# Kernel optimization log

Hardware: AMD Instinct MI355X
Metric: run time of the kernel (lower is better)

## Reference

```python
import math
import jax
import jax.numpy as jnp
from jax import lax

D_MODEL = 1024
BATCH = 2
SEQ = 8192
DEPTH = 2

GRID_W = 64
CTX_LEN = 256

F32 = jnp.float32
NORM_EPS = 1e-6

DN_ALPHA = (2.0 * DEPTH) ** 0.25
DN_BETA = (8.0 * DEPTH) ** -0.25

MLA_HEADS = 8
MLA_NOPE = 64
MLA_ROPE = 32
MLA_V = 64
MLA_Q_LORA = 384
MLA_KV_LORA = 256
MLA_SCALE = (MLA_NOPE + MLA_ROPE) ** -0.5
ROPE_BASE = 10000.0
Q_BLOCK = 128

S5_WIDTH = 512
S5_GROUP = 16
S5_GROUPS = S5_WIDTH // S5_GROUP
S5_STATE = 64
S5_DT_MIN = 1e-3
S5_DT_MAX = 1e-1

EVEN_IN = MLA_Q_LORA + MLA_KV_LORA + MLA_ROPE + S5_WIDTH
EVEN_MIX = MLA_HEADS * MLA_V + S5_WIDTH

HG_HEADS = 8
HG_DK = 128
HG_DV = D_MODEL // HG_HEADS
HG_WIDTH = HG_HEADS * HG_DK
HG_VWIDTH = HG_HEADS * HG_DV
HG_IN = 3 * HG_WIDTH + 2 * HG_VWIDTH
HG_CHUNK = 64

FFN_HIDDEN = 2816
CONV_WIDTH = 3

N_EVEN = (DEPTH + 1) // 2
N_ODD = DEPTH // 2


def _layer_norm(x, g, b):
    xf = x.astype(F32)
    mu = jnp.mean(xf, -1, keepdims=True)
    var = jnp.mean(jnp.square(xf - mu), -1, keepdims=True)
    y = (xf - mu) * lax.rsqrt(var + NORM_EPS)
    return (y * g.astype(F32) + b.astype(F32)).astype(x.dtype)


def _rms_norm(x, g):
    xf = x.astype(F32)
    y = xf * lax.rsqrt(jnp.mean(jnp.square(xf), -1, keepdims=True) + NORM_EPS)
    return (y * g.astype(F32)).astype(x.dtype)


def _axial_rope_tables(length):
    rows = length // GRID_W
    row = jnp.repeat(jnp.arange(rows, dtype=F32), GRID_W)
    col = jnp.tile(jnp.arange(GRID_W, dtype=F32), rows)
    n_freq = MLA_ROPE // 4
    inv = ROPE_BASE ** (-jnp.arange(n_freq, dtype=F32) / n_freq)
    ar = row[:, None] * inv
    ac = col[:, None] * inv
    ang = jnp.concatenate([ar, ar, ac, ac], axis=-1)
    return jnp.cos(ang), jnp.sin(ang)


def _rope(x, cos, sin):
    xs = x.reshape(x.shape[:-1] + (2, 2, MLA_ROPE // 4))
    rot = jnp.stack([-xs[..., 1, :], xs[..., 0, :]], axis=-2).reshape(x.shape)
    return (x * cos + rot * sin).astype(x.dtype)


def _mla_qkv(cq, ckv, kr, q_norm, w_uq, kv_norm, w_ukv, rope):
    b, l = cq.shape[:2]
    q = (_rms_norm(cq, q_norm) @ w_uq).reshape(b, l, MLA_HEADS, MLA_NOPE + MLA_ROPE)
    kv = (_rms_norm(ckv, kv_norm) @ w_ukv).reshape(b, l, MLA_HEADS, MLA_NOPE + MLA_V)
    q_nope, q_rope = q[..., :MLA_NOPE], q[..., MLA_NOPE:]
    k_nope, v = kv[..., :MLA_NOPE], kv[..., MLA_NOPE:]
    if rope is not None:
        cos, sin = rope
        q_rope = _rope(q_rope, cos[:, None], sin[:, None])
        kr = _rope(kr, cos, sin)
    q = jnp.concatenate([q_nope, q_rope], -1)
    k = jnp.concatenate([k_nope, jnp.broadcast_to(kr[:, :, None, :], (b, l, MLA_HEADS, MLA_ROPE))], -1)
    return q, k, v


def _softmax_attend(q, k, v):
    s = jnp.einsum('bqhd,bkhd->bhqk', q, k, preferred_element_type=F32) * MLA_SCALE
    p = jax.nn.softmax(s, axis=-1).astype(v.dtype)
    return jnp.einsum('bhqk,bkhd->bqhd', p, v)


def _blocked_attend(q, k, v):
    b, l, h, d = q.shape
    qb = q.reshape(b, l // Q_BLOCK, Q_BLOCK, h, d).transpose(1, 0, 2, 3, 4)
    ob = lax.map(lambda qq: _softmax_attend(qq, k, v), qb)
    return ob.transpose(1, 0, 2, 3, 4).reshape(b, l, h, v.shape[-1])


def _s5_discretize(lam_re, lam_im, log_dt, b_re, b_im):
    lam_re, lam_im = lam_re.astype(F32), lam_im.astype(F32)
    dt = jnp.exp(log_dt.astype(F32))[:, None]
    mag = jnp.exp(lam_re * dt)
    lb_re = mag * jnp.cos(lam_im * dt)
    lb_im = mag * jnp.sin(lam_im * dt)
    den = lam_re * lam_re + lam_im * lam_im
    nr = lb_re - 1.0
    fr = (nr * lam_re + lb_im * lam_im) / den
    fi = (lb_im * lam_re - nr * lam_im) / den
    b_re, b_im = b_re.astype(F32), b_im.astype(F32)
    bb_re = fr[..., None] * b_re - fi[..., None] * b_im
    bb_im = fr[..., None] * b_im + fi[..., None] * b_re
    return lb_re, lb_im, bb_re, bb_im


def _s5_combine(e1, e2):
    a1r, a1i, b1r, b1i = e1
    a2r, a2i, b2r, b2i = e2
    return (a2r * a1r - a2i * a1i,
            a2r * a1i + a2i * a1r,
            a2r * b1r - a2i * b1i + b2r,
            a2r * b1i + a2i * b1r + b2i)


def _s5_states(u, lb_re, lb_im, bb_re, bb_im, h0):
    x_re = jnp.einsum('blgp,gnp->blgn', u, bb_re)
    x_im = jnp.einsum('blgp,gnp->blgn', u, bb_im)
    if h0 is not None:
        h_re, h_im = h0
        x_re = x_re.at[:, 0].add(lb_re * h_re - lb_im * h_im)
        x_im = x_im.at[:, 0].add(lb_re * h_im + lb_im * h_re)
    a_re = jnp.broadcast_to(lb_re, x_re.shape)
    a_im = jnp.broadcast_to(lb_im, x_im.shape)
    _, _, s_re, s_im = lax.associative_scan(_s5_combine, (a_re, a_im, x_re, x_im), axis=1)
    return s_re, s_im


def _s5_bidirectional(u, disc, c_re, c_im, h0s, need_out):
    y = None
    finals = []
    for d in range(2):
        ud = u if d == 0 else jnp.flip(u, 1)
        s_re, s_im = _s5_states(ud, *disc[d], None if h0s is None else h0s[d])
        finals.append((s_re[:, -1], s_im[:, -1]))
        if need_out:
            yd = (jnp.einsum('blgn,gpn->blgp', s_re, c_re[d].astype(F32))
                  - jnp.einsum('blgn,gpn->blgp', s_im, c_im[d].astype(F32)))
            yd = yd if d == 0 else jnp.flip(yd, 1)
            y = yd if y is None else y + yd
    return y, finals


def _even_mixer(u_ctx, u_lat, w_in, q_norm, w_uq, kv_norm, w_ukv, lam_re, lam_im, log_dt,
                b_re, b_im, c_re, c_im, d_skip, w_glu, w_out, need_ctx):
    cuts = [MLA_Q_LORA, MLA_Q_LORA + MLA_KV_LORA, MLA_Q_LORA + MLA_KV_LORA + MLA_ROPE]
    cq_c, ckv_c, kr_c, s_c = jnp.split(u_ctx @ w_in, cuts, axis=-1)
    cq_l, ckv_l, kr_l, s_l = jnp.split(u_lat @ w_in, cuts, axis=-1)
    b, l = u_lat.shape[:2]
    lc = u_ctx.shape[1]
    rope = _axial_rope_tables(l)
    q_c, k_c, v_c = _mla_qkv(cq_c, ckv_c, kr_c, q_norm, w_uq, kv_norm, w_ukv, None)
    q_l, k_l, v_l = _mla_qkv(cq_l, ckv_l, kr_l, q_norm, w_uq, kv_norm, w_ukv, rope)
    k_all = jnp.concatenate([k_c, k_l], axis=1)
    v_all = jnp.concatenate([v_c, v_l], axis=1)
    att_l = _blocked_attend(q_l, k_all, v_all).reshape(b, l, MLA_HEADS * MLA_V)
    disc = [_s5_discretize(lam_re[d], lam_im[d], log_dt[d], b_re[d], b_im[d]) for d in range(2)]
    us_c = s_c.astype(F32).reshape(b, lc, S5_GROUPS, S5_GROUP)
    us_l = s_l.astype(F32).reshape(b, l, S5_GROUPS, S5_GROUP)
    ys_c, fin_c = _s5_bidirectional(us_c, disc, c_re, c_im, None, need_ctx)
    ys_l, _ = _s5_bidirectional(us_l, disc, c_re, c_im, fin_c, True)
    d_g = d_skip.astype(F32).reshape(S5_GROUPS, S5_GROUP)

    def s5_out(y, us):
        z = (y + d_g * us).reshape(us.shape[0], us.shape[1], S5_WIDTH)
        z = jax.nn.gelu(z).astype(u_lat.dtype)
        return z * jax.nn.sigmoid(z @ w_glu)

    y_lat = jnp.concatenate([att_l, s5_out(ys_l, us_l)], -1) @ w_out
    y_ctx = None
    if need_ctx:
        att_c = _softmax_attend(q_c, k_c, v_c).reshape(b, lc, MLA_HEADS * MLA_V)
        y_ctx = jnp.concatenate([att_c, s5_out(ys_c, us_c)], -1) @ w_out
    return y_ctx, y_lat


def _hgrn_chunk_scan(q, k, v, logf, s0):
    b, l, h, _ = q.shape
    nc = l // HG_CHUNK

    def to_chunks(t):
        return t.reshape(b, nc, HG_CHUNK, h, t.shape[-1]).transpose(1, 0, 3, 2, 4)

    tri = jnp.tril(jnp.ones((HG_CHUNK, HG_CHUNK), dtype=bool))[:, :, None]

    def step(state, xs):
        qc, kc, vc, gc = xs
        cum = jnp.cumsum(gc, axis=-2)
        last = cum[..., -1:, :]
        dec = jnp.exp(jnp.where(tri, cum[..., :, None, :] - cum[..., None, :, :], -jnp.inf))
        scores = jnp.einsum('bhtk,bhsk,bhtsk->bhts', qc, kc, dec)
        o = (jnp.einsum('bhts,bhsv->bhtv', scores, vc)
             + jnp.einsum('bhtk,bhkv->bhtv', qc * jnp.exp(cum), state))
        state = (jnp.exp(last)[..., 0, :, None] * state
                 + jnp.einsum('bhsk,bhsv->bhkv', kc * jnp.exp(last - cum), vc))
        return state, o

    s_fin, o = lax.scan(step, s0, (to_chunks(q), to_chunks(k), to_chunks(v), to_chunks(logf)))
    o = o.transpose(1, 0, 3, 2, 4).reshape(b, l, h, v.shape[-1])
    return o, s_fin


def _hgrn_final_state(k, v, logf):
    tail = jnp.flip(jnp.cumsum(jnp.flip(logf, 1), axis=1), 1) - logf
    return jnp.einsum('blhk,blhv->bhkv', k * jnp.exp(tail), v)


def _odd_mixer(u_ctx, u_lat, w_in, lb, norm_g, w_out, need_ctx):
    cuts = [HG_WIDTH, 2 * HG_WIDTH, 3 * HG_WIDTH, 3 * HG_WIDTH + HG_VWIDTH]

    def prep(u):
        bb, ll = u.shape[:2]
        q, ff, fb, i, g = jnp.split(u @ w_in, cuts, axis=-1)
        heads = lambda t: t.astype(F32).reshape(bb, ll, HG_HEADS, -1)
        dirs = []
        for d, fpre in enumerate((ff, fb)):
            lbd = lb[d].reshape(HG_HEADS, HG_DK)
            f = lbd + (1.0 - lbd) * jax.nn.sigmoid(heads(fpre))
            dirs.append((1.0 - f, jnp.log(f)))
        return heads(q), heads(i), g, dirs

    q_c, v_c, g_c, dirs_c = prep(u_ctx)
    q_l, v_l, g_l, dirs_l = prep(u_lat)
    ident = lambda t: t
    flip = lambda t: jnp.flip(t, 1)
    o_c = None
    o_l = None
    for d in range(2):
        fl = ident if d == 0 else flip
        k_c, lf_c = dirs_c[d]
        k_l, lf_l = dirs_l[d]
        if need_ctx:
            s0 = jnp.zeros((u_ctx.shape[0], HG_HEADS, HG_DK, HG_DV), F32)
            oc, s_c = _hgrn_chunk_scan(fl(q_c), fl(k_c), fl(v_c), fl(lf_c), s0)
# ... rest of the reference not shown
```

## Files before the change

kernel.hip:

```cpp
#include <hip/hip_runtime.h>
#include <cstdio>
#include <cstdint>
#include <cmath>
namespace pg8 {
#define PG8_LAS __attribute__((address_space(3)))
typedef unsigned short bf16_t;
typedef short bf16x8 __attribute__((ext_vector_type(8)));
typedef float f32x4 __attribute__((ext_vector_type(4)));
typedef unsigned u32x4 __attribute__((ext_vector_type(4)));
constexpr int BM = 256, BK = 64, HALF = 128, HTB = HALF * BK * 2  , STAGE_BYTES = 8 * HTB, NXCD = 8, WGM = 8;

__host__ __device__ __forceinline__ int lds_byte(int r, int c) { const int st = (r >> 4) * 2 + (c >> 5), rr = r & 15, cc = c & 31, ob = rr * 64 + cc * 2; return st * 1024 + (ob ^ (((ob >> 9) & 1) << 5)); }
__host__ __device__ __forceinline__ void stage_rc(int b, int& R, int& C) { const int st = b / 1024, sb = b % 1024, swz = sb ^ (((sb >> 9) & 1) << 5); R = (st >> 1) * 16 + swz / 64; C = (st & 1) * 32 + (swz % 64) / 2; }
__host__ __device__ __forceinline__ int perm32(int rho) { const int n = rho >> 4, i = rho & 15; return 8 * (i >> 2) + 4 * n + (i & 3); }

struct Unit { int pm, pn; };
struct Gemm { const bf16_t* A; const bf16_t* Bt; int M, N, K, lda, ldb; };

struct StaticOrder {
    int nM, nN, nwg, G, c;
    __host__ __device__ void init(int M, int N, int G_, int c_) { nM = M / BM; nN = N / BM; nwg = nM * nN; G = G_; c = c_; }
    __host__ __device__ bool next(int i, Unit& u) const {
        const long L = (long)i * G + c; if (L >= nwg) return false;
        int wgid = (int)L; { const int q = nwg / NXCD, r = nwg % NXCD, xcd = wgid % NXCD, off = wgid / NXCD; wgid = (xcd < r ? xcd * (q + 1) : r * (q + 1) + (xcd - r) * q) + off; }
// ... 161 lines not shown
constexpr int EVEN_IN = 1184, EVEN_IN_PAD = 1280, CQKV_LD = 672;
constexpr int FFH = 2816, FFG = 1408;
constexpr int TQK = SEQ + CTXL;
constexpr float NORM_EPS = 1e-6f;
constexpr float DN_ALPHA = 1.41421356237f;
constexpr float QSCALE = 0.10206207261596577f * 1.4426950408889634f;

constexpr size_t MiB = 1u << 20;
constexpr size_t WS_CTL = 0, CTL_ZERO_BYTES = 1 * MiB;
constexpr size_t WS_MOD = 1 * MiB;
constexpr size_t WS_LBV = WS_MOD + 160 * 1024;
constexpr size_t WS_ROPE = WS_LBV + 16 * 1024;
constexpr size_t WS_HGINT = 2 * MiB, WS_HGOUTT = 12 * MiB, WS_F1T1 = 14 * MiB, WS_F2T1 = 25 * MiB;
constexpr size_t WS_A = 31 * MiB;
constexpr size_t WS_XC = 64 * MiB;
constexpr size_t WS_WIN0 = 66 * MiB, WS_WUQ = WS_WIN0 + 2560 * 1024, WS_WUKV = WS_WUQ + 768 * 1024, WS_WGLU = WS_WUKV + 512 * 1024,
                 WS_WOUT0 = WS_WGLU + 512 * 1024, WS_F1T0 = 72 * MiB + 512 * 1024, WS_F2T0 = WS_F1T0 + 11 * MiB;
constexpr size_t WS_R = 89 * MiB;
constexpr size_t WS_CQKV = WS_R;
constexpr size_t WS_UG = WS_R + 22 * MiB;
constexpr size_t WS_WF = WS_R + 39 * MiB;
constexpr size_t WS_WC = WS_R + 64 * MiB;
constexpr size_t WS_TOEP = WS_R + 80 * MiB;
constexpr size_t WS_T0 = WS_R + 82 * MiB;
constexpr size_t WS_A64 = WS_T0 + 128 * 1024;
constexpr size_t WS_FIN = WS_R + 83 * MiB;
constexpr size_t WS_SIN = WS_R + 92 * MiB;
constexpr size_t WS_Z = WS_R + 97 * MiB;
constexpr size_t WS_MIX = WS_R + 134 * MiB;
constexpr size_t WS_QB = WS_R + 39 * MiB;
constexpr size_t WS_KB = 31 * MiB;
constexpr size_t WS_VB = WS_R + 114 * MiB;
constexpr size_t WS_AB = WS_R;
constexpr size_t WS_GB = WS_R + 4 * MiB;
constexpr size_t WS_H = WS_R;
constexpr size_t WS_HG = WS_R + 91 * MiB;
constexpr size_t WS_QFFI = 66 * MiB;
constexpr size_t WS_G = 198 * MiB;
constexpr size_t WS_O = WS_A;
constexpr size_t WS_SLAB1 = WS_R;
constexpr size_t WS_SLAB2 = WS_R + 140 * MiB;
constexpr size_t WS_END = 256 * MiB;
static_assert(WS_F2T0 + 5632 * 1024 <= WS_R, "layer-0 weights");
static_assert(WS_MIX + (size_t)TT * 1024 * 2 <= WS_END && WS_G + (size_t)TT * 1024 * 2 <= WS_END && WS_HG + (size_t)TT * FFG * 2 <= WS_END, "ws map");
static_assert(WS_WF + 16 * MiB <= WS_WC && WS_QB + (size_t)16 * TQK * 96 * 2 <= WS_WC && WS_WC + 16 * MiB <= WS_TOEP && WS_TOEP + 2 * MiB <= WS_T0 && WS_T0 + MiB <= WS_FIN && WS_FIN + (size_t)32 * 264 * 256 * 4 <= WS_SIN && WS_SIN + (size_t)32 * 264 * 256 * 2 <= WS_Z && WS_Z + (size_t)TT * 512 * 2 <= WS_VB && WS_VB + (size_t)16 * TQK * 64 * 2 <= WS_MIX && WS_KB + (size_t)16 * TQK * 96 * 2 <= WS_XC, "ws map 2");

constexpr int CW_BAR = 4096;
constexpr int RING_OFF = 0, RING_BYTES = 131072;
constexpr int LDSCTL_OFF = RING_BYTES, MISC_OFF = LDSCTL_OFF + 320;
constexpr int LDS_BYTES = 147456;

#define GAS __attribute__((address_space(1)))
#define LAS __attribute__((address_space(3)))
typedef unsigned short bf16;
typedef unsigned v4u __attribute__((ext_vector_type(4)));
typedef unsigned v2u __attribute__((ext_vector_type(2)));
typedef float f32x4 __attribute__((ext_vector_type(4)));
typedef GAS unsigned gu32;
#define RLX_AGENT __ATOMIC_RELAXED, __HIP_MEMORY_SCOPE_AGENT
#define LDS_WAIT() asm volatile("s_waitcnt lgkmcnt(0)" ::: "memory")
__device__ __forceinline__ unsigned f2bf(float f) { unsigned u = __builtin_bit_cast(unsigned, f); return (u + 0x7fffu + ((u >> 16) & 1u)) >> 16; }
__device__ __forceinline__ unsigned pk2(float lo, float hi) { return f2bf(lo) | (f2bf(hi) << 16); }
__device__ __forceinline__ float bflo(unsigned w) { return __builtin_bit_cast(float, w << 16); }
__device__ __forceinline__ float bfhi(unsigned w) { return __builtin_bit_cast(float, w & 0xffff0000u); }
__device__ __forceinline__ float bf2f(bf16 h) { return __builtin_bit_cast(float, (unsigned)h << 16); }
__device__ __forceinline__ void unpack8(v4u w, float* x) { x[0] = bflo(w.x); x[1] = bfhi(w.x); x[2] = bflo(w.y); x[3] = bfhi(w.y); x[4] = bflo(w.z); x[5] = bfhi(w.z); x[6] = bflo(w.w); x[7] = bfhi(w.w); }
__device__ __forceinline__ v4u pack8(const float* x) { v4u w; w.x = pk2(x[0], x[1]); w.y = pk2(x[2], x[3]); w.z = pk2(x[4], x[5]); w.w = pk2(x[6], x[7]); return w; }
__device__ __forceinline__ float sigmoidf_(float x) { return 1.0f / (1.0f + __expf(-x)); }
__device__ __forceinline__ float siluf_(float x) { return x / (1.0f + __expf(-x)); }
__device__ __forceinline__ float gelu_tanh(float x) { const float u = 0.7978845608028654f * (x + 0.044715f * x * x * x); return 0.5f * x * (1.0f + tanhf(u)); }
__device__ __forceinline__ float wave_sum(float v) {
#pragma unroll
    for (int o = 1; o < 64; o <<= 1) v += __shfl_xor(v, o);
    return v;
}

#define XB_TMO      128
// ... 75 lines not shown
    const unsigned lo = __builtin_amdgcn_readfirstlane(p[0]), hi = __builtin_amdgcn_readfirstlane(p[1]);
    return (const float*)(((unsigned long long)hi << 32) | lo);
}
__device__ __forceinline__ unsigned char* ws_(const Frame& F) { return (unsigned char*)inp(F, 31); }
__device__ __forceinline__ float* out_(const Frame& F) { return (float*)inp(F, 32); }
__device__ __forceinline__ int modrow_of(int m) { return m < TL ? (m >> 13) : 2; }
__device__ __forceinline__ const float* xin_row(const Frame& F, int m) { return m < TL ? inp(F, 0) + (size_t)m * D : inp(F, 2) + (size_t)(m - TL) * D; }
__device__ __forceinline__ float* xres_row(const Frame& F, int m) { return m < TL ? out_(F) + (size_t)m * D : (float*)(ws_(F) + WS_XC) + (size_t)(m - TL) * D; }
__device__ __forceinline__ const float* modvec(const Frame& F, int layer, int mr, int part) { return (const float*)(ws_(F) + WS_MOD) + (size_t)(layer * 3 + mr) * 6144 + part * 1024; }

__device__ __forceinline__ void tr_item(const float* W, int ldw, int k0, int n0, bf16* dst, int dpitch, LAS float* scr, int lane) {
    { f32x4 v[8];
#pragma unroll
      for (int i = 0; i < 8; ++i) v[i] = *(const GAS f32x4*)(W + (size_t)(k0 + 8 * i + (lane >> 3)) * ldw + n0 + 4 * (lane & 7));
#pragma unroll
      for (int i = 0; i < 8; ++i) { LAS float* d = scr + (8 * i + (lane >> 3)) * 33 + 4 * (lane & 7); d[0] = v[i].x; d[1] = v[i].y; d[2] = v[i].z; d[3] = v[i].w; } }
    LDS_WAIT(); asm volatile("" ::: "memory");
    const int c = lane & 7;
#pragma unroll
    for (int j = 0; j < 4; ++j) { const int n = (lane >> 3) + 8 * j; const LAS float* s = scr + (8 * c) * 33 + n;
        v4u o; o.x = pk2(s[0 * 33], s[1 * 33]); o.y = pk2(s[2 * 33], s[3 * 33]); o.z = pk2(s[4 * 33], s[5 * 33]); o.w = pk2(s[6 * 33], s[7 * 33]);
        *(GAS v4u*)(dst + (size_t)n * dpitch + 8 * c) = o; }
    LDS_WAIT(); asm volatile("" ::: "memory");
}
__device__ __forceinline__ bool tr_plain(int& r, const float* W, int K, int N, bf16* WT, LAS float* scr, int lane) {
    const int nblk = N / 32, cnt = (K / 64) * nblk;
    if (r >= cnt) { r -= cnt; return false; }
    const int kb = r / nblk, nb = r % nblk;
    tr_item(W, N, 64 * kb, 32 * nb, WT + (size_t)(32 * nb) * K + 64 * kb, K, scr, lane); return true;
}
__device__ __forceinline__ bool tr_ffn1(int& r, const float* W, bf16* WT, LAS float* scr, int lane) {
    const int nblk = 5632 / 32, cnt = 16 * nblk;
    if (r >= cnt) { r -= cnt; return false; }
    const int kb = r / nblk, nb = r % nblk, n0 = 32 * nb, half = n0 / FFH, j = n0 % FFH, g = j / FFG, jj = j % FFG, drow = g * FFH + (jj >> 7) * 256 + half * 128 + (jj & 127);
    tr_item(W, 5632, 64 * kb, n0, WT + (size_t)drow * 1024 + 64 * kb, 1024, scr, lane); return true;
}
__device__ __forceinline__ void p0_prologue(Frame& F) {
    {
        LAS float* sv = (LAS float*)(F.lds + RING_OFF);
        LAS float* red = sv + 3072;
        for (int i = F.tid; i < 3072; i += 512) { const int r = i >> 10, k = i & 1023; const float cv = (r < 2) ? inp(F, 1)[r * 1024 + k] : inp(F, 3)[k]; sv[i] = cv / (1.0f + __expf(-cv)); }
        __syncthreads();
        for (int it = blockIdx.x; it < 192; it += F.G) {
            const int layer = it / 96, cg = it % 96, col = cg * 64 + F.lane, k0 = F.wave * 128;
            const float* w = inp(F, 4) + ((size_t)layer * 1024 + k0) * 6144 + col;
            float a0 = 0.f, a1 = 0.f, a2 = 0.f;
#pragma unroll 16
            for (int k = 0; k < 128; ++k) { const float wv = w[(size_t)k * 6144]; a0 += sv[k0 + k] * wv; a1 += sv[1024 + k0 + k] * wv; a2 += sv[2048 + k0 + k] * wv; }
            red[(F.wave * 3 + 0) * 64 + F.lane] = a0; red[(F.wave * 3 + 1) * 64 + F.lane] = a1; red[(F.wave * 3 + 2) * 64 + F.lane] = a2;
            __syncthreads();
            if (F.tid < 192) { const int r = F.tid >> 6, l = F.tid & 63; float s = inp(F, 5)[layer * 6144 + cg * 64 + l];
#pragma unroll
                for (int wv = 0; wv < 8; ++wv) s += red[(wv * 3 + r) * 64 + l];
                ((float*)(ws_(F) + WS_MOD))[(size_t)(layer * 3 + r) * 6144 + cg * 64 + l] = s; }
            __syncthreads();
        }
        __syncthreads();
    }
    {
        const int gt = F.vcu * 512 + F.tid, NT = F.G * 512;
        for (int i = gt; i < 2048; i += NT) { const int dir = i >> 10, c = i & 1023; const float l0 = inp(F, 28)[(0 * 2 + dir) * 1024 + c], l1 = inp(F, 28)[(1 * 2 + dir) * 1024 + c];
            ((float*)(ws_(F) + WS_LBV))[i] = 1.0f / (1.0f + expf(l0 - l1)); }
        for (int i = gt; i < 1024; i += NT) { const int pos = i >> 3, f = i & 7; const float inv = powf(10000.0f, -(float)f / 8.0f); const float ang = (float)pos * inv;
            ((float*)(ws_(F) + WS_ROPE))[2 * i] = cosf(ang); ((float*)(ws_(F) + WS_ROPE))[2 * i + 1] = sinf(ang); }
        for (int i = gt; i < 96 * 1024 / 8; i += NT) ((GAS v4u*)(ws_(F) + WS_WIN0 + (size_t)1184 * 1024 * 2))[i] = (v4u){0u, 0u, 0u, 0u};
    }
    {
// ... 75 lines not shown
#pragma unroll
                for (int j = 0; j < 8; ++j) ss += x[j] * x[j]; }
            const float sc = 1.f / sqrtf(wave_sum(ss) * (1.f / 384.f) + NORM_EPS);
            if (act) {
#pragma unroll
                for (int j = 0; j < 8; ++j) x[j] = x[j] * sc * inp(F, 13)[8 * F.lane + j];
                *(GAS v4u*)(row + 8 * F.lane) = pack8(x); }
        }
        {
            float x[8]; float ss = 0.f; const bool act = F.lane < 32;
            if (act) { unpack8(*(const GAS v4u*)(row + 384 + 8 * F.lane), x);
#pragma unroll
                for (int j = 0; j < 8; ++j) ss += x[j] * x[j]; }
            const float sc = 1.f / sqrtf(wave_sum(ss) * (1.f / 256.f) + NORM_EPS);
            if (act) {
#pragma unroll
                for (int j = 0; j < 8; ++j) x[j] = x[j] * sc * inp(F, 15)[8 * F.lane + j];
                *(GAS v4u*)(row + 384 + 8 * F.lane) = pack8(x); }
        }
        {
            const bool isctx = m >= TL; const int b = isctx ? ((m - TL) >> 8) : (m >> 13), t = isctx ? ((m - TL) & 255) : (m & 8191), tk = isctx ? t : CTXL + t;
            const int h = F.lane >> 3, i0 = (F.lane & 7) * 4;
            const v2u w = *(const GAS v2u*)(row + 640 + i0);
            float x[4] = {bflo(w.x), bfhi(w.x), bflo(w.y), bfhi(w.y)}, o[4];
#pragma unroll
            for (int j = 0; j < 4; ++j) { const float p = __shfl_xor(x[j], 2); const int idx = i0 + j, a = idx >> 4, half = (idx >> 3) & 1, f = idx & 7, pos = a ? (t & 63) : (t >> 6);
                const float cs = rope[2 * (pos * 8 + f)], sn = rope[2 * (pos * 8 + f) + 1];
                o[j] = isctx ? x[j] : (half ? x[j] * cs + p * sn : x[j] * cs - p * sn); }
            v2u ow; ow.x = pk2(o[0], o[1]); ow.y = pk2(o[2], o[3]);
            *(GAS v2u*)(Kb + ((size_t)(b * 8 + h) * TQK + tk) * 96 + 64 + i0) = ow;
        }
    }
}
__device__ __forceinline__ void ph_convfix(Frame& F, int nrows, int layer, int grp) {
    const int gw = F.vcu * NWAVES + F.wave, NGW = F.G * NWAVES;
    const bf16* AB = (const bf16*)(ws_(F) + WS_AB); const bf16* GB = (const bf16*)(ws_(F) + WS_GB); bf16* HG = (bf16*)(ws_(F) + WS_HG);
    const float* cw = inp(F, 9) + (size_t)layer * 3 * FFH + grp * FFG; const float* cb = inp(F, 10) + (size_t)layer * FFH + grp * FFG;
    const int nedge = (nrows / 64) * 2;
    for (int er = gw; er < nedge; er += NGW) {
        const int g64 = er >> 1, which = er & 1, m = 64 * g64 + (which ? 63 : 0);
        const bool isctx = m >= TL; const int t = isctx ? ((m - TL) & 255) : (m & 8191), len = isctx ? CTXL : SEQ;
        const bool hp = t > 0, hn = t < len - 1;
        const bf16* ac_ = AB + (size_t)(g64 * 4 + (which ? 3 : 0)) * FFG;
        const bf16* ap_ = which ? AB + (size_t)(g64 * 4 + 2) * FFG : AB + (size_t)((g64 - 1) * 4 + 3) * FFG;
        const bf16* an_ = which ? AB + (size_t)((g64 + 1) * 4 + 0) * FFG : AB + (size_t)(g64 * 4 + 1) * FFG;
        const bf16* gt_ = GB + (size_t)(g64 * 2 + which) * FFG;
#pragma unroll
        for (int ci = 0; ci < 3; ++ci) { const int ch = F.lane + 64 * ci; if (ch >= FFG / 8) break;
            const int j0 = 8 * ch; float ac[8], ap[8], an[8], gt[8], o[8];
            unpack8(*(const GAS v4u*)(ac_ + j0), ac); unpack8(*(const GAS v4u*)(gt_ + j0), gt);
            if (hp) unpack8(*(const GAS v4u*)(ap_ + j0), ap); else {
#pragma unroll
                for (int j = 0; j < 8; ++j) ap[j] = 0.f; }
            if (hn) unpack8(*(const GAS v4u*)(an_ + j0), an); else {
#pragma unroll
                for (int j = 0; j < 8; ++j) an[j] = 0.f; }
#pragma unroll
            for (int j = 0; j < 8; ++j) { const float cv = cb[j0 + j] + cw[j0 + j] * ap[j] + cw[FFH + j0 + j] * ac[j] + cw[2 * FFH + j0 + j] * an[j]; o[j] = siluf_(cv) * gt[j]; }
            *(GAS v4u*)(HG + (size_t)m * FFG + j0) = pack8(o);
        }
    }
}
__device__ __forceinline__ void ph_hg_gate(Frame& F) {
    const int gw = F.vcu * NWAVES + F.wave, NGW = F.G * NWAVES;
    bf16* O = (bf16*)(ws_(F) + WS_O); const bf16* G = (const bf16*)(ws_(F) + WS_G);
    const int c0 = 16 * F.lane; float ng[16];
#pragma unroll
    for (int j = 0; j < 16; ++j) ng[j] = inp(F, 29)[(c0 + j) & 127];
    for (int m = gw; m < TL; m += NGW) {
        float o[16], g[16]; unpack8(*(const GAS v4u*)(O + (size_t)m * D + c0), o); unpack8(*(const GAS v4u*)(O + (size_t)m * D + c0 + 8), o + 8);
        unpack8(*(const GAS v4u*)(G + (size_t)m * D + c0), g); unpack8(*(const GAS v4u*)(G + (size_t)m * D + c0 + 8), g + 8);
        float ss = 0.f;
#pragma unroll
        for (int j = 0; j < 16; ++j) ss += o[j] * o[j];
        ss += __shfl_xor(ss, 1); ss += __shfl_xor(ss, 2); ss += __shfl_xor(ss, 4);
        const float sc = 1.f / sqrtf(ss * (1.f / 128.f) + NORM_EPS);
#pragma unroll
        for (int j = 0; j < 16; ++j) o[j] = o[j] * sc * ng[j] * siluf_(g[j]);
        *(GAS v4u*)(O + (size_t)m * D + c0) = pack8(o); *(GAS v4u*)(O + (size_t)m * D + c0 + 8) = pack8(o + 8);
    }
}

typedef short bf16x8_t __attribute__((ext_vector_type(8)));
typedef float f32x16 __attribute__((ext_vector_type(16)));
__device__ __forceinline__ int crow(int r, int hi) { return (r & 3) + 8 * (r >> 2) + 4 * hi; }
constexpr int NCH = TT / 64;
__device__ __forceinline__ void p0_s5_tables(Frame& F) {
    LAS unsigned char* L = F.lds + RING_OFF;
    LAS double* lam = (LAS double*)L;
    LAS float* bb = (LAS float*)(L + 1024);
    LAS float* cc = (LAS float*)(L + 1024 + 8192);
    LAS float* pw = (LAS float*)(L + 1024 + 16384);
// ... 477 lines not shown
        if (row < TL) { float* xp = xl + (size_t)row * D + col; const f32x4 xo = *(const GAS f32x4*)xp; *(GAS f32x4*)xp = (first ? xo * DN_ALPHA : xo) + gv * v; }
        else { float* xp = xc + (size_t)(row - TL) * D + col; *(GAS f32x4*)xp = *(const GAS f32x4*)xp + gv * v; }
    }
};
struct FHgIn {
    bf16* qffi; bf16* g;
    __device__ __forceinline__ void operator()(int row, int col, f32x4 v0, f32x4 v1) const {
        v4u w; w.x = pg8::cvt_pk_bf16(v0[0], v0[1]); w.y = pg8::cvt_pk_bf16(v0[2], v0[3]); w.z = pg8::cvt_pk_bf16(v1[0], v1[1]); w.w = pg8::cvt_pk_bf16(v1[2], v1[3]);
        if (col < 4096) *(GAS v4u*)(qffi + (size_t)row * 4096 + col) = w; else *(GAS v4u*)(g + (size_t)row * D + (col - 4096)) = w;
    }
};
struct EpiConvGate {
    static constexpr bool PERM = true, AFTER_DRAIN = false;
    bf16* hg; bf16* ab; bf16* gb; const float* cw; const float* cb;
    __device__ __forceinline__ void operator()(const pg8::f32x4 (&acc)[2][2][4][2], const pg8::Unit& u, int wr, int wc, int fr, int fq) const {
        const int hc0 = 128 * u.pn + 32 * wc + 8 * fq;
#pragma unroll
        for (int ai = 0; ai < 2; ++ai) {
            const int rowbase = u.pm * 256 + 128 * ai + 64 * wr, g64 = rowbase >> 6;
#pragma unroll
            for (int n = 0; n < 2; ++n) {
                const int hc = hc0 + 4 * n;
                const f32x4 w0 = *(const GAS f32x4*)(cw + hc), w1 = *(const GAS f32x4*)(cw + FFH + hc), w2 = *(const GAS f32x4*)(cw + 2 * FFH + hc), b0 = *(const GAS f32x4*)(cb + hc);
                float out[4][4];
#pragma unroll
                for (int e = 0; e < 4; ++e) { float a[4], up[4], dn[4], l15[4], l0[4];
#pragma unroll
                    for (int m = 0; m < 4; ++m) { a[m] = acc[ai][0][m][n][e]; up[m] = __shfl_up(a[m], 1, 16); dn[m] = __shfl_down(a[m], 1, 16); l15[m] = __shfl(a[m], 15, 16); l0[m] = __shfl(a[m], 0, 16); }
#pragma unroll
                    for (int m = 0; m < 4; ++m) { const float prev = fr > 0 ? up[m] : (m > 0 ? l15[m > 0 ? m - 1 : 0] : 0.f), next = fr < 15 ? dn[m] : (m < 3 ? l0[m < 3 ? m + 1 : 3] : 0.f);
                        const float cv = b0[e] + w0[e] * prev + w1[e] * a[m] + w2[e] * next; out[m][e] = siluf_(cv) * acc[ai][1][m][n][e]; } }
#pragma unroll
                for (int m = 0; m < 4; ++m) { const int r64 = 16 * m + fr, row = rowbase + r64;
                    if (r64 != 0 && r64 != 63) { v2u w; w.x = pk2(out[m][0], out[m][1]); w.y = pk2(out[m][2], out[m][3]); *(GAS v2u*)(hg + (size_t)row * FFG + hc) = w; }
                    if (r64 <= 1 || r64 >= 62) { const int slot = r64 <= 1 ? r64 : r64 - 60; const f32x4 ra = acc[ai][0][m][n];
                        v2u w; w.x = pk2(ra[0], ra[1]); w.y = pk2(ra[2], ra[3]); *(GAS v2u*)(ab + (size_t)(g64 * 4 + slot) * FFG + hc) = w;
                        if (r64 == 0 || r64 == 63) { const f32x4 rg = acc[ai][1][m][n]; v2u wg; wg.x = pk2(rg[0], rg[1]); wg.y = pk2(rg[2], rg[3]); *(GAS v2u*)(gb + (size_t)(g64 * 2 + (r64 == 63 ? 1 : 0)) * FFG + hc) = wg; } }
                }
                __builtin_amdgcn_sched_barrier(0);
            }
        }
    }
};
template <class E> __device__ __forceinline__ void run_gemm_off(Frame& F, const bf16* A, int lda, const bf16* Bt, int ldb, int M, int N, int K, const E& e, int boff) {
    pg8::Gemm g{A, Bt, M, N, K, lda, ldb}; pg8::StaticOrder S; S.init(M, N, F.G, (int)((blockIdx.x + F.G - boff) % F.G));
    pg8::gemm_phase<E, pg8::StaticOrder, true, true>(F.lds + RING_OFF, g, S, e);
}
template <class E> __device__ __forceinline__ void run_gemm(Frame& F, const bf16* A, int lda, const bf16* Bt, int ldb, int M, int N, int K, const E& e) {
    pg8::Gemm g{A, Bt, M, N, K, lda, ldb}; pg8::StaticOrder S; S.init(M, N, F.G, (int)blockIdx.x);
    pg8::gemm_phase<E, pg8::StaticOrder, true, true>(F.lds + RING_OFF, g, S, e);
}

constexpr int NPH = 32;
struct Args { const float* in[31]; float* out; unsigned char* ws; int ph_lo, ph_hi; };
__global__ void __launch_bounds__(NWAVES * 64, 2) mk_fwd(Args args) {
    extern __shared__ __attribute__((aligned(16))) unsigned char lds[];
    Frame F;
    F.lds = (LAS unsigned char*)lds;
    F.tid = threadIdx.x; F.lane = F.tid & 63; F.wave = __builtin_amdgcn_readfirstlane(F.tid >> 6);
    F.G = gridDim.x; { const int bx = blockIdx.x; F.vcu = (F.G % 8 == 0) ? (bx % 8) * (F.G / 8) + bx / 8 : bx; }
    for (int u = F.tid; u < (LDS_BYTES - LDSCTL_OFF) / 4; u += NWAVES * 64) ((LAS unsigned*)(F.lds + LDSCTL_OFF))[u] = 0u;
    __syncthreads();
    if (F.tid == 0) {
#pragma unroll
        for (int i = 0; i < 31; ++i) ((LAS unsigned long long*)(F.lds + PTR_OFF))[i] = (unsigned long long)args.in[i];
        ((LAS unsigned long long*)(F.lds + PTR_OFF))[31] = (unsigned long long)args.ws; ((LAS unsigned long long*)(F.lds + PTR_OFF))[32] = (unsigned long long)args.out;
    }
    __syncthreads();
    const int lo = args.ph_lo, hi = args.ph_hi;
    const bool multi = (hi - lo) > 1;
    if (multi) (void)xcd_barrier_post((unsigned*)ws_(F) + CW_BAR, (volatile LAS unsigned*)(F.lds + MISC_OFF) + 8);
#ifndef ONLY_PHASE
#define ONLY_PHASE -1
#endif
#define WSP ws_(F)
#define MODP ((const float*)(ws_(F) + WS_MOD))
#define ABUF ((bf16*)(ws_(F) + WS_A))
#ifndef SKIP_PHASE
#define SKIP_PHASE -1
#endif
#define IN(k) ((ONLY_PHASE < 0 || ONLY_PHASE == (k)) && SKIP_PHASE != (k) && lo <= (k) && (k) < hi)
#define SEAM(k) do { if (IN(k) && IN((k) + 1)) { XcdBarrier bar_; bar_.bar = (unsigned*)ws_(F) + CW_BAR; bar_.x = xb_xcc_id(); bar_.st = (volatile LAS unsigned*)(F.lds + MISC_OFF) + 8; xcd_barrier(bar_); } asm volatile("" : "+v"(F.tid), "+v"(F.lane)); } while (0)
    int pk = 0;
#ifndef REPEAT_PHASE
#define REPEAT_PHASE -1
#endif
#define PHASE(...) do { if (IN(pk)) { __VA_ARGS__ } if (REPEAT_PHASE == pk && IN(pk)) { { XcdBarrier bar_; bar_.bar = (unsigned*)ws_(F) + CW_BAR; bar_.x = xb_xcc_id(); bar_.st = (volatile LAS unsigned*)(F.lds + MISC_OFF) + 8; xcd_barrier(bar_); } asm volatile("" : "+v"(F.tid), "+v"(F.lane)); { __VA_ARGS__ } } SEAM(pk); ++pk; } while (0)
    PHASE( p0_prologue(F); p0_s5_tables(F); );
    PHASE( ph_init_rows(F); );
    PHASE( pg8::Epi8<FInProj> e{{(bf16*)(WSP + WS_CQKV), (bf16*)(WSP + WS_UG)}}; run_gemm(F, ABUF, D, (const bf16*)(WSP + WS_WIN0), D, TT, EVEN_IN_PAD, D, e); );
    PHASE( ph_s5_finals(F); );
    PHASE( ph_s5_carry(F); );
    PHASE( ph_mla_norm(F); );
    PHASE(
        { pg8::Epi8<FQ> e{{(bf16*)(WSP + WS_QB), (const float*)(WSP + WS_ROPE)}}; run_gemm(F, (const bf16*)(WSP + WS_CQKV), CQKV_LD, (const bf16*)(WSP + WS_WUQ), 384, TT, 768, 384, e); }
        { pg8::Epi8<FKV> e{{(bf16*)(WSP + WS_KB), (bf16*)(WSP + WS_VB)}}; run_gemm(F, (const bf16*)(WSP + WS_CQKV) + 384, CQKV_LD, (const bf16*)(WSP + WS_WUKV), 256, TT, 1024, 256, e); }
    );
    PHASE( ph_s5_out(F); );
    PHASE( ph_attn(F); );
    PHASE( pg8::Epi8<FGlu> e{{(const bf16*)(WSP + WS_Z), (bf16*)(WSP + WS_MIX)}}; run_gemm(F, (const bf16*)(WSP + WS_Z), 512, (const bf16*)(WSP + WS_WGLU), 512, TT, 512, 512, e); );
    PHASE( pg8::Epi4<FResid> e{{out_(F), (float*)(WSP + WS_XC), MODP + 0 * 3 * 6144 + 2 * 1024, 1, 0}}; run_gemm(F, (const bf16*)(WSP + WS_MIX), D, (const bf16*)(WSP + WS_WOUT0), D, TT, D, D, e); );
    PHASE( ph_layernorm(F, TT, 0, 0, 0, 3, nullptr, 0); );
#pragma unroll
    for (int grp = 0; grp < 2; ++grp) {
        PHASE( EpiConvGate e{(bf16*)(WSP + WS_HG), (bf16*)(WSP + WS_AB), (bf16*)(WSP + WS_GB), inp(F, 9) + (size_t)0 * 3 * FFH + grp * FFG, inp(F, 10) + (size_t)0 * FFH + grp * FFG}; run_gemm(F, ABUF, D, (const bf16*)(WSP + WS_F1T0) + (size_t)grp * FFH * D, D, TT, FFH, D, e); );
        PHASE( ph_convfix(F, TT, 0, grp); );
        PHASE( pg8::Epi4<FResid> e{{out_(F), (float*)(WSP + WS_XC), MODP + 0 * 3 * 6144 + 5 * 1024, grp == 0 ? 1 : 0, 0}}; run_gemm(F, (const bf16*)(WSP + WS_HG), FFG, (const bf16*)(WSP + WS_F2T0) + grp * FFG, FFH, TT, D, FFG, e); );
    }
    PHASE( ph_layernorm(F, TT, 0, 1, 1, 0, nullptr, 0); );
    PHASE( pg8::Epi8<FHgIn> e{{(bf16*)(WSP + WS_QFFI), (bf16*)(WSP + WS_G)}}; run_gemm(F, ABUF, D, (const bf16*)(WSP + WS_HGINT), D, TT, 5120, D, e); );
    PHASE( ph_hgrn_states(F); );
    PHASE( ph_hgrn_out(F); );
    PHASE( ph_hg_gate(F); );
    PHASE( pg8::Epi4<FResid> e{{out_(F), (float*)(WSP + WS_XC), MODP + 1 * 3 * 6144 + 2 * 1024, 1, 0}}; run_gemm(F, (const bf16*)(WSP + WS_O), D, (const bf16*)(WSP + WS_HGOUTT), D, TL, D, D, e); );
    PHASE( ph_layernorm(F, TL, 1, 0, 1, 3); );
#pragma unroll
    for (int grp = 0; grp < 2; ++grp) {
        PHASE( EpiConvGate e{(bf16*)(WSP + WS_HG), (bf16*)(WSP + WS_AB), (bf16*)(WSP + WS_GB), inp(F, 9) + (size_t)1 * 3 * FFH + grp * FFG, inp(F, 10) + (size_t)1 * FFH + grp * FFG}; run_gemm(F, ABUF, D, (const bf16*)(WSP + WS_F1T1) + (size_t)grp * FFH * D, D, TL, FFH, D, e); );
        PHASE( ph_convfix(F, TL, 1, grp); );
        PHASE( pg8::Epi4<FResid> e{{out_(F), (float*)(WSP + WS_XC), MODP + 1 * 3 * 6144 + 5 * 1024, grp == 0 ? 1 : 0, 0}}; run_gemm(F, (const bf16*)(WSP + WS_HG), FFG, (const bf16*)(WSP + WS_F2T1) + grp * FFG, FFH, TL, D, FFG, e); );
    }
    PHASE( ph_layernorm(F, TL, 1, 1, -1, 0); );
#undef PHASE
#undef IN
#undef SEAM
}

extern "C" void kernel_launch(void* const* d_in, const int* in_sizes, int n_in, void* d_out, int out_size, void* d_ws, size_t ws_size, hipStream_t stream) {
    static int grid = 0;
    if (grid == 0) {
        if (n_in != 31 || out_size != TL * D || ws_size < WS_END) { fprintf(stderr, "kernel_launch: unexpected shapes n_in %d out %d ws %zu\n", n_in, out_size, ws_size); grid = -1; return; }
        int dev = 0, cus = 0;
        if (hipGetDevice(&dev) != hipSuccess || hipDeviceGetAttribute(&cus, hipDeviceAttributeMultiprocessorCount, dev) != hipSuccess) { grid = -1; return; }
        if (hipFuncSetAttribute((const void*)mk_fwd, hipFuncAttributeMaxDynamicSharedMemorySize, LDS_BYTES) != hipSuccess) { fprintf(stderr, "kernel_launch: hipFuncSetAttribute failed\n"); grid = -1; return; }
        int per_cu = 0;
        if (hipOccupancyMaxActiveBlocksPerMultiprocessor(&per_cu, (const void*)mk_fwd, NWAVES * 64, LDS_BYTES) != hipSuccess || per_cu < 1) fprintf(stderr, "kernel_launch: occupancy query says %d\n", per_cu);
        (void)hipGetLastError();
        grid = cus;
    }
    if (grid < 0) return;
    if (hipMemsetAsync((char*)d_ws + WS_CTL, 0, CTL_ZERO_BYTES, stream) != hipSuccess) return;
    Args a{};
    for (int i = 0; i < 31; ++i) a.in[i] = (const float*)d_in[i];
    a.out = (float*)d_out; a.ws = (unsigned char*)d_ws;
#ifndef MK_ONE_LAUNCH
#define MK_ONE_LAUNCH 1
#endif
    if (MK_ONE_LAUNCH) { a.ph_lo = 0; a.ph_hi = NPH; hipLaunchKernelGGL(mk_fwd, dim3(grid), dim3(NWAVES * 64), LDS_BYTES, stream, a); }
    else for (int p = 0; p < NPH; ++p) { a.ph_lo = p; a.ph_hi = p + 1; hipLaunchKernelGGL(mk_fwd, dim3(grid), dim3(NWAVES * 64), LDS_BYTES, stream, a); }
}
```

Measured before the change: 2.463 ms.

## Merge the two FFN hidden-channel groups into one full-width GEMM pass

The ConvFFN previously ran in two channel groups, each with its own up-projection GEMM, conv edge fix-up and down-projection GEMM. Now one full-width up GEMM (N = 2*FFH), one conv fix-up and one down GEMM with K = FFH cover all channels. The FFN1 weight transpose layout and the workspace buffers (HG, AB, GB) are re-laid for full-width rows, which removes six grid-wide phases and their barriers and gives larger GEMMs. In exchange the HG intermediate doubles in size and uses more workspace and cache, and the workspace map was moved to fit it.

```diff
diff --git a/kernel.hip b/kernel.hip
--- a/kernel.hip
+++ b/kernel.hip
@@ -217,9 +217,9 @@
 constexpr size_t WS_KB = 31 * MiB;
 constexpr size_t WS_VB = WS_R + 114 * MiB;
 constexpr size_t WS_AB = WS_R;
-constexpr size_t WS_GB = WS_R + 4 * MiB;
+constexpr size_t WS_GB = WS_R + 8 * MiB;
 constexpr size_t WS_H = WS_R;
-constexpr size_t WS_HG = WS_R + 91 * MiB;
+constexpr size_t WS_HG = WS_R + 16 * MiB;
 constexpr size_t WS_QFFI = 66 * MiB;
 constexpr size_t WS_G = 198 * MiB;
 constexpr size_t WS_O = WS_A;
@@ -227,7 +227,7 @@
 constexpr size_t WS_SLAB2 = WS_R + 140 * MiB;
 constexpr size_t WS_END = 256 * MiB;
 static_assert(WS_F2T0 + 5632 * 1024 <= WS_R, "layer-0 weights");
-static_assert(WS_MIX + (size_t)TT * 1024 * 2 <= WS_END && WS_G + (size_t)TT * 1024 * 2 <= WS_END && WS_HG + (size_t)TT * FFG * 2 <= WS_END, "ws map");
+static_assert(WS_MIX + (size_t)TT * 1024 * 2 <= WS_END && WS_G + (size_t)TT * 1024 * 2 <= WS_END && WS_HG + (size_t)TT * FFH * 2 <= WS_END, "ws map");
 static_assert(WS_WF + 16 * MiB <= WS_WC && WS_QB + (size_t)16 * TQK * 96 * 2 <= WS_WC && WS_WC + 16 * MiB <= WS_TOEP && WS_TOEP + 2 * MiB <= WS_T0 && WS_T0 + MiB <= WS_FIN && WS_FIN + (size_t)32 * 264 * 256 * 4 <= WS_SIN && WS_SIN + (size_t)32 * 264 * 256 * 2 <= WS_Z && WS_Z + (size_t)TT * 512 * 2 <= WS_VB && WS_VB + (size_t)16 * TQK * 64 * 2 <= WS_MIX && WS_KB + (size_t)16 * TQK * 96 * 2 <= WS_XC, "ws map 2");
 
 constexpr int CW_BAR = 4096;
@@ -369,7 +369,7 @@
 __device__ __forceinline__ bool tr_ffn1(int& r, const float* W, bf16* WT, LAS float* scr, int lane) {
     const int nblk = 5632 / 32, cnt = 16 * nblk;
     if (r >= cnt) { r -= cnt; return false; }
-    const int kb = r / nblk, nb = r % nblk, n0 = 32 * nb, half = n0 / FFH, j = n0 % FFH, g = j / FFG, jj = j % FFG, drow = g * FFH + (jj >> 7) * 256 + half * 128 + (jj & 127);
+    const int kb = r / nblk, nb = r % nblk, n0 = 32 * nb, half = n0 / FFH, j = n0 % FFH, drow = (j >> 7) * 256 + half * 128 + (j & 127);
     tr_item(W, 5632, 64 * kb, n0, WT + (size_t)drow * 1024 + 64 * kb, 1024, scr, lane); return true;
 }
 __device__ __forceinline__ void p0_prologue(Frame& F) {
@@ -511,21 +511,21 @@
         }
     }
 }
-__device__ __forceinline__ void ph_convfix(Frame& F, int nrows, int layer, int grp) {
+__device__ __forceinline__ void ph_convfix(Frame& F, int nrows, int layer) {
     const int gw = F.vcu * NWAVES + F.wave, NGW = F.G * NWAVES;
     const bf16* AB = (const bf16*)(ws_(F) + WS_AB); const bf16* GB = (const bf16*)(ws_(F) + WS_GB); bf16* HG = (bf16*)(ws_(F) + WS_HG);
-    const float* cw = inp(F, 9) + (size_t)layer * 3 * FFH + grp * FFG; const float* cb = inp(F, 10) + (size_t)layer * FFH + grp * FFG;
+    const float* cw = inp(F, 9) + (size_t)layer * 3 * FFH; const float* cb = inp(F, 10) + (size_t)layer * FFH;
     const int nedge = (nrows / 64) * 2;
     for (int er = gw; er < nedge; er += NGW) {
         const int g64 = er >> 1, which = er & 1, m = 64 * g64 + (which ? 63 : 0);
         const bool isctx = m >= TL; const int t = isctx ? ((m - TL) & 255) : (m & 8191), len = isctx ? CTXL : SEQ;
         const bool hp = t > 0, hn = t < len - 1;
-        const bf16* ac_ = AB + (size_t)(g64 * 4 + (which ? 3 : 0)) * FFG;
-        const bf16* ap_ = which ? AB + (size_t)(g64 * 4 + 2) * FFG : AB + (size_t)((g64 - 1) * 4 + 3) * FFG;
-        const bf16* an_ = which ? AB + (size_t)((g64 + 1) * 4 + 0) * FFG : AB + (size_t)(g64 * 4 + 1) * FFG;
-        const bf16* gt_ = GB + (size_t)(g64 * 2 + which) * FFG;
-#pragma unroll
-        for (int ci = 0; ci < 3; ++ci) { const int ch = F.lane + 64 * ci; if (ch >= FFG / 8) break;
+        const bf16* ac_ = AB + (size_t)(g64 * 4 + (which ? 3 : 0)) * FFH;
+        const bf16* ap_ = which ? AB + (size_t)(g64 * 4 + 2) * FFH : AB + (size_t)((g64 - 1) * 4 + 3) * FFH;
+        const bf16* an_ = which ? AB + (size_t)((g64 + 1) * 4 + 0) * FFH : AB + (size_t)(g64 * 4 + 1) * FFH;
+        const bf16* gt_ = GB + (size_t)(g64 * 2 + which) * FFH;
+#pragma unroll
+        for (int ci = 0; ci < 6; ++ci) { const int ch = F.lane + 64 * ci; if (ch >= FFH / 8) break;
             const int j0 = 8 * ch; float ac[8], ap[8], an[8], gt[8], o[8];
             unpack8(*(const GAS v4u*)(ac_ + j0), ac); unpack8(*(const GAS v4u*)(gt_ + j0), gt);
             if (hp) unpack8(*(const GAS v4u*)(ap_ + j0), ap); else {
@@ -536,7 +536,7 @@
                 for (int j = 0; j < 8; ++j) an[j] = 0.f; }
 #pragma unroll
             for (int j = 0; j < 8; ++j) { const float cv = cb[j0 + j] + cw[j0 + j] * ap[j] + cw[FFH + j0 + j] * ac[j] + cw[2 * FFH + j0 + j] * an[j]; o[j] = siluf_(cv) * gt[j]; }
-            *(GAS v4u*)(HG + (size_t)m * FFG + j0) = pack8(o);
+            *(GAS v4u*)(HG + (size_t)m * FFH + j0) = pack8(o);
         }
     }
 }
@@ -1080,10 +1080,10 @@
                         const float cv = b0[e] + w0[e] * prev + w1[e] * a[m] + w2[e] * next; out[m][e] = siluf_(cv) * acc[ai][1][m][n][e]; } }
 #pragma unroll
                 for (int m = 0; m < 4; ++m) { const int r64 = 16 * m + fr, row = rowbase + r64;
-                    if (r64 != 0 && r64 != 63) { v2u w; w.x = pk2(out[m][0], out[m][1]); w.y = pk2(out[m][2], out[m][3]); *(GAS v2u*)(hg + (size_t)row * FFG + hc) = w; }
+                    if (r64 != 0 && r64 != 63) { v2u w; w.x = pk2(out[m][0], out[m][1]); w.y = pk2(out[m][2], out[m][3]); *(GAS v2u*)(hg + (size_t)row * FFH + hc) = w; }
                     if (r64 <= 1 || r64 >= 62) { const int slot = r64 <= 1 ? r64 : r64 - 60; const f32x4 ra = acc[ai][0][m][n];
-                        v2u w; w.x = pk2(ra[0], ra[1]); w.y = pk2(ra[2], ra[3]); *(GAS v2u*)(ab + (size_t)(g64 * 4 + slot) * FFG + hc) = w;
-                        if (r64 == 0 || r64 == 63) { const f32x4 rg = acc[ai][1][m][n]; v2u wg; wg.x = pk2(rg[0], rg[1]); wg.y = pk2(rg[2], rg[3]); *(GAS v2u*)(gb + (size_t)(g64 * 2 + (r64 == 63 ? 1 : 0)) * FFG + hc) = wg; } }
+                        v2u w; w.x = pk2(ra[0], ra[1]); w.y = pk2(ra[2], ra[3]); *(GAS v2u*)(ab + (size_t)(g64 * 4 + slot) * FFH + hc) = w;
+                        if (r64 == 0 || r64 == 63) { const f32x4 rg = acc[ai][1][m][n]; v2u wg; wg.x = pk2(rg[0], rg[1]); wg.y = pk2(rg[2], rg[3]); *(GAS v2u*)(gb + (size_t)(g64 * 2 + (r64 == 63 ? 1 : 0)) * FFH + hc) = wg; } }
                 }
                 __builtin_amdgcn_sched_barrier(0);
             }
@@ -1099,7 +1099,7 @@
     pg8::gemm_phase<E, pg8::StaticOrder, true, true>(F.lds + RING_OFF, g, S, e);
 }
 
-constexpr int NPH = 32;
+constexpr int NPH = 26;
 struct Args { const float* in[31]; float* out; unsigned char* ws; int ph_lo, ph_hi; };
 __global__ void __launch_bounds__(NWAVES * 64, 2) mk_fwd(Args args) {
     extern __shared__ __attribute__((aligned(16))) unsigned char lds[];
@@ -1149,12 +1149,9 @@
     PHASE( pg8::Epi8<FGlu> e{{(const bf16*)(WSP + WS_Z), (bf16*)(WSP + WS_MIX)}}; run_gemm(F, (const bf16*)(WSP + WS_Z), 512, (const bf16*)(WSP + WS_WGLU), 512, TT, 512, 512, e); );
     PHASE( pg8::Epi4<FResid> e{{out_(F), (float*)(WSP + WS_XC), MODP + 0 * 3 * 6144 + 2 * 1024, 1, 0}}; run_gemm(F, (const bf16*)(WSP + WS_MIX), D, (const bf16*)(WSP + WS_WOUT0), D, TT, D, D, e); );
     PHASE( ph_layernorm(F, TT, 0, 0, 0, 3, nullptr, 0); );
-#pragma unroll
-    for (int grp = 0; grp < 2; ++grp) {
-        PHASE( EpiConvGate e{(bf16*)(WSP + WS_HG), (bf16*)(WSP + WS_AB), (bf16*)(WSP + WS_GB), inp(F, 9) + (size_t)0 * 3 * FFH + grp * FFG, inp(F, 10) + (size_t)0 * FFH + grp * FFG}; run_gemm(F, ABUF, D, (const bf16*)(WSP + WS_F1T0) + (size_t)grp * FFH * D, D, TT, FFH, D, e); );
-        PHASE( ph_convfix(F, TT, 0, grp); );
-        PHASE( pg8::Epi4<FResid> e{{out_(F), (float*)(WSP + WS_XC), MODP + 0 * 3 * 6144 + 5 * 1024, grp == 0 ? 1 : 0, 0}}; run_gemm(F, (const bf16*)(WSP + WS_HG), FFG, (const bf16*)(WSP + WS_F2T0) + grp * FFG, FFH, TT, D, FFG, e); );
-    }
+    PHASE( EpiConvGate e{(bf16*)(WSP + WS_HG), (bf16*)(WSP + WS_AB), (bf16*)(WSP + WS_GB), inp(F, 9), inp(F, 10)}; run_gemm(F, ABUF, D, (const bf16*)(WSP + WS_F1T0), D, TT, 2 * FFH, D, e); );
+    PHASE( ph_convfix(F, TT, 0); );
+    PHASE( pg8::Epi4<FResid> e{{out_(F), (float*)(WSP + WS_XC), MODP + 0 * 3 * 6144 + 5 * 1024, 1, 0}}; run_gemm(F, (const bf16*)(WSP + WS_HG), FFH, (const bf16*)(WSP + WS_F2T0), FFH, TT, D, FFH, e); );
     PHASE( ph_layernorm(F, TT, 0, 1, 1, 0, nullptr, 0); );
     PHASE( pg8::Epi8<FHgIn> e{{(bf16*)(WSP + WS_QFFI), (bf16*)(WSP + WS_G)}}; run_gemm(F, ABUF, D, (const bf16*)(WSP + WS_HGINT), D, TT, 5120, D, e); );
     PHASE( ph_hgrn_states(F); );
@@ -1162,12 +1159,9 @@
     PHASE( ph_hg_gate(F); );
     PHASE( pg8::Epi4<FResid> e{{out_(F), (float*)(WSP + WS_XC), MODP + 1 * 3 * 6144 + 2 * 1024, 1, 0}}; run_gemm(F, (const bf16*)(WSP + WS_O), D, (const bf16*)(WSP + WS_HGOUTT), D, TL, D, D, e); );
     PHASE( ph_layernorm(F, TL, 1, 0, 1, 3); );
-#pragma unroll
-    for (int grp = 0; grp < 2; ++grp) {
-        PHASE( EpiConvGate e{(bf16*)(WSP + WS_HG), (bf16*)(WSP + WS_AB), (bf16*)(WSP + WS_GB), inp(F, 9) + (size_t)1 * 3 * FFH + grp * FFG, inp(F, 10) + (size_t)1 * FFH + grp * FFG}; run_gemm(F, ABUF, D, (const bf16*)(WSP + WS_F1T1) + (size_t)grp * FFH * D, D, TL, FFH, D, e); );
-        PHASE( ph_convfix(F, TL, 1, grp); );
-        PHASE( pg8::Epi4<FResid> e{{out_(F), (float*)(WSP + WS_XC), MODP + 1 * 3 * 6144 + 5 * 1024, grp == 0 ? 1 : 0, 0}}; run_gemm(F, (const bf16*)(WSP + WS_HG), FFG, (const bf16*)(WSP + WS_F2T1) + grp * FFG, FFH, TL, D, FFG, e); );
-    }
+    PHASE( EpiConvGate e{(bf16*)(WSP + WS_HG), (bf16*)(WSP + WS_AB), (bf16*)(WSP + WS_GB), inp(F, 9) + (size_t)3 * FFH, inp(F, 10) + FFH}; run_gemm(F, ABUF, D, (const bf16*)(WSP + WS_F1T1), D, TL, 2 * FFH, D, e); );
+    PHASE( ph_convfix(F, TL, 1); );
+    PHASE( pg8::Epi4<FResid> e{{out_(F), (float*)(WSP + WS_XC), MODP + 1 * 3 * 6144 + 5 * 1024, 1, 0}}; run_gemm(F, (const bf16*)(WSP + WS_HG), FFH, (const bf16*)(WSP + WS_F2T1), FFH, TL, D, FFH, e); );
     PHASE( ph_layernorm(F, TL, 1, 1, -1, 0); );
 #undef PHASE
 #undef IN
```

Result: faster. 2.379 ms (-3.4%).
